# Kernel tuning notes

Measured on AMD Instinct MI355X. Metric: run time of the kernel, lower is better.

The kernel has to match this reference:

```python
import jax, jax.numpy as jnp
from jax import lax
import numpy as np

D_MODEL = 1024
BATCH = 8
SEQ = 4096
DEPTH = 4

HEAD_DIM = 64
N_NSA_HEADS = 8
N_NSA_KV = 2
NSA_GROUP = N_NSA_HEADS // N_NSA_KV
N_FOX_HEADS = 8
MIX_WIDTH = (N_NSA_HEADS + N_FOX_HEADS) * HEAD_DIM
N_BRANCH = 3
CMP_LEN = 32
CMP_STRIDE = 16
CMP_HIDDEN = 256
SEL_BLOCK = 64
SEL_TOPK = 16
WINDOW = 512
Q_BLOCK = 128
SEL_Q_BLOCK = 32
ROPE_THETA = 500000.0
ROPE_DIMS = HEAD_DIM // 4
D_FF = 4 * D_MODEL
NORM_EPS = 1e-6
NEG_INF = -1e30
FORCED_SCORE = 1e4
NSA_Q_COLS = N_NSA_HEADS * HEAD_DIM
KV_COLS = N_NSA_KV * HEAD_DIM
NSA_GATE_COLS = N_NSA_HEADS * N_BRANCH
FOX_COLS = N_FOX_HEADS * HEAD_DIM
FOX_F_COLS = N_FOX_HEADS
COL_SIZES = (NSA_Q_COLS, KV_COLS, KV_COLS, KV_COLS, KV_COLS, KV_COLS, KV_COLS, NSA_GATE_COLS, FOX_COLS, FOX_COLS, FOX_COLS, FOX_F_COLS)
IN_COLS = NSA_Q_COLS + 6 * KV_COLS + NSA_GATE_COLS + 3 * FOX_COLS + FOX_F_COLS


def _rms_norm(x, g):
    xf = x.astype(jnp.float32)
    y = xf * lax.rsqrt(jnp.mean(xf * xf, axis=-1, keepdims=True) + NORM_EPS)
    return (y * g.astype(jnp.float32)).astype(x.dtype)


def _partial_rope(x, pos):
    half = ROPE_DIMS // 2
    inv_freq = ROPE_THETA ** (-jnp.arange(half, dtype=jnp.float32) * 2.0 / ROPE_DIMS)
    ang = pos.astype(jnp.float32)[:, None] * inv_freq[None, :]
    cos, sin = jnp.cos(ang), jnp.sin(ang)
    xf = x.astype(jnp.float32)
    x1, x2 = xf[..., :half], xf[..., half:ROPE_DIMS]
    out = jnp.concatenate([x1 * cos - x2 * sin, x1 * sin + x2 * cos, xf[..., ROPE_DIMS:]], axis=-1)
    return out.astype(x.dtype)


def _masked_softmax(s, mask):
    return jax.nn.softmax(jnp.where(mask, s, NEG_INF), axis=-1)


def _unblock(t, axis):
    t = jnp.moveaxis(t, 0, axis)
    shp = t.shape
    return t.reshape(shp[:axis] + (shp[axis] * shp[axis + 1],) + shp[axis + 2:])


def _importance_map(seq):
    n_cmp = (seq - CMP_LEN) // CMP_STRIDE + 1
    n_sel = seq // SEL_BLOCK
    cs = np.arange(n_cmp)[:, None] * CMP_STRIDE
    ss = np.arange(n_sel)[None, :] * SEL_BLOCK
    overlap = np.clip(np.minimum(cs + CMP_LEN, ss + SEL_BLOCK) - np.maximum(cs, ss), 0, None)
    return jnp.asarray(overlap / CMP_LEN, dtype=jnp.float32)


def _compress(kv, pos_emb, w1, b1, w2, b2):
    b, g, s, d = kv.shape
    r = CMP_LEN // CMP_STRIDE
    n_chunk = s // CMP_STRIDE
    n_cmp = n_chunk - r + 1
    chunks = kv.reshape(b, g, n_chunk, CMP_STRIDE, d)
    blocks = jnp.concatenate([chunks[:, :, j:j + n_cmp] for j in range(r)], axis=3)
    blocks = (blocks + pos_emb).reshape(b, g, n_cmp, CMP_LEN * d)
    hid = jax.nn.gelu(blocks @ w1 + b1)
    return hid @ w2 + b2


def _nsa_mixer(q, k_c, v_c, k_s, v_s, k_w, v_w, gate_logits, gate_bias,
               pos_k, w1_k, b1_k, w2_k, b2_k, pos_v, w1_v, b1_v, w2_v, b2_v):
    b, s, _, d = q.shape
    pos = jnp.arange(s)
    scale = HEAD_DIM ** -0.5
    q = q.reshape(b, s, N_NSA_KV, NSA_GROUP, d).transpose(0, 2, 3, 1, 4)
    q_rot = _partial_rope(q, pos)
    k_c, v_c, k_s, v_s, k_w, v_w = (t.transpose(0, 2, 1, 3) for t in (k_c, v_c, k_s, v_s, k_w, v_w))
    kc = _compress(k_c, pos_k, w1_k, b1_k, w2_k, b2_k)
    vc = _compress(v_c, pos_v, w1_v, b1_v, w2_v, b2_v)
    n_cmp = kc.shape[2]
    cmp_end = jnp.arange(n_cmp) * CMP_STRIDE + CMP_LEN - 1
    imp_map = _importance_map(s)
    n_sel = s // SEL_BLOCK
    top_k = min(SEL_TOPK, n_sel)
    k_s_rot = _partial_rope(k_s, pos)
    pad = ((0, 0), (0, 0), (WINDOW, 0), (0, 0))
    k_w_pad = jnp.pad(_partial_rope(k_w, pos), pad)
    v_w_pad = jnp.pad(v_w, pad)
    blk = jnp.arange(n_sel)

    def block_fn(i):
        q0 = i * Q_BLOCK
        qpos = q0 + jnp.arange(Q_BLOCK)
        qp = lax.dynamic_slice_in_dim(q, q0, Q_BLOCK, axis=3)
        qr = lax.dynamic_slice_in_dim(q_rot, q0, Q_BLOCK, axis=3)
        sc = jnp.einsum('bghqd,bgnd->bghqn', qp, kc).astype(jnp.float32) * scale
        mc = cmp_end[None, :] <= qpos[:, None]
        pc = _masked_softmax(sc, mc) * mc
        o_cmp = jnp.einsum('bghqn,bgnd->bghqd', pc.astype(vc.dtype), vc)
        imp = jnp.einsum('bghqn,nj->bgqj', pc, imp_map)
        cur = qpos // SEL_BLOCK
        valid = blk[None, :] * SEL_BLOCK <= qpos[:, None]
        forced = (blk[None, :] == 0) | (blk[None, :] == cur[:, None]) | (blk[None, :] == cur[:, None] - 1)
        score = jnp.where(forced, FORCED_SCORE, jnp.where(valid, imp, -1.0))
        _, idx = lax.top_k(score, top_k)
        kw = lax.dynamic_slice_in_dim(k_w_pad, q0, WINDOW + Q_BLOCK, axis=2)
        vw = lax.dynamic_slice_in_dim(v_w_pad, q0, WINDOW + Q_BLOCK, axis=2)
        kpos = q0 - WINDOW + jnp.arange(WINDOW + Q_BLOCK)
        mw = (kpos[None, :] <= qpos[:, None]) & (kpos[None, :] > qpos[:, None] - WINDOW) & (kpos[None, :] >= 0)
        sw = jnp.einsum('bghqd,bgkd->bghqk', qr, kw).astype(jnp.float32) * scale
        pw = _masked_softmax(sw, mw)
        o_win = jnp.einsum('bghqk,bgkd->bghqd', pw.astype(vw.dtype), vw)
        return o_cmp, o_win, idx

    o_cmp, o_win, sel_idx = lax.map(block_fn, jnp.arange(s // Q_BLOCK))
    o_cmp = _unblock(o_cmp, 3)
    o_win = _unblock(o_win, 3)
    sel_idx = _unblock(sel_idx, 2)

    kb = k_s_rot.reshape(b, N_NSA_KV, n_sel, SEL_BLOCK, d)
    vb = v_s.reshape(b, N_NSA_KV, n_sel, SEL_BLOCK, d)
    gather = jax.vmap(jax.vmap(lambda blocks, ix: blocks[ix]))
    n_keys = top_k * SEL_BLOCK

    def sel_fn(c):
        q0 = c * SEL_Q_BLOCK
        qpos = q0 + jnp.arange(SEL_Q_BLOCK)
        qr = lax.dynamic_slice_in_dim(q_rot, q0, SEL_Q_BLOCK, axis=3)
        ix = lax.dynamic_slice_in_dim(sel_idx, q0, SEL_Q_BLOCK, axis=2)
        kg = gather(kb, ix)
        vg = gather(vb, ix).reshape(b, N_NSA_KV, SEL_Q_BLOCK, n_keys, d)
        kpos = ix[..., None] * SEL_BLOCK + jnp.arange(SEL_BLOCK)
        m = (kpos <= qpos[None, None, :, None, None]).reshape(b, N_NSA_KV, 1, SEL_Q_BLOCK, n_keys)
        ss = jnp.einsum('bghqd,bgqnkd->bghqnk', qr, kg).astype(jnp.float32) * scale
        ps = _masked_softmax(ss.reshape(b, N_NSA_KV, NSA_GROUP, SEL_Q_BLOCK, n_keys), m)
        return jnp.einsum('bghqm,bgqmd->bghqd', ps.astype(vg.dtype), vg)

    o_sel = _unblock(lax.map(sel_fn, jnp.arange(s // SEL_Q_BLOCK)), 3)

    g = jax.nn.sigmoid((gate_logits + gate_bias).astype(jnp.float32)).astype(q.dtype)
    g = g.reshape(b, s, N_NSA_KV, NSA_GROUP, N_BRANCH).transpose(0, 2, 3, 1, 4)
    o = g[..., 0:1] * o_cmp + g[..., 1:2] * o_sel + g[..., 2:3] * o_win
    return o.transpose(0, 3, 1, 2, 4).reshape(b, s, N_NSA_HEADS * d)


def _fox_mixer(q, k, v, f_logits, f_bias):
    b, s, h, d = q.shape
    scale = HEAD_DIM ** -0.5
    q, k, v = (t.transpose(0, 2, 1, 3) for t in (q, k, v))
    log_f = jax.nn.log_sigmoid(f_logits.astype(jnp.float32) + f_bias.astype(jnp.float32))
    cum = jnp.cumsum(log_f, axis=1).transpose(0, 2, 1)
    outs = []
    for i in range(s // Q_BLOCK):
        q0, q1 = i * Q_BLOCK, (i + 1) * Q_BLOCK
        logits = (jnp.einsum('bhqd,bhkd->bhqk', q[:, :, q0:q1], k[:, :, :q1]).astype(jnp.float32) * scale
                  + cum[:, :, q0:q1, None] - cum[:, :, None, :q1])
        mask = jnp.arange(q1)[None, :] <= jnp.arange(q0, q1)[:, None]
        p = _masked_softmax(logits, mask)
        outs.append(jnp.einsum('bhqk,bhkd->bhqd', p.astype(v.dtype), v[:, :, :q1]))
    o = jnp.concatenate(outs, axis=2)
    return o.transpose(0, 2, 1, 3).reshape(b, s, h * d)


def setup_inputs(seed: int = 0) -> dict:
    key = jax.random.key(seed)
    ks = jax.random.split(key, 22)
    f32 = jnp.float32
    nrm = lambda k, shape, fan_in: jax.random.normal(k, shape, f32) * (fan_in ** -0.5)
    small = lambda k, shape, sc: sc * jax.random.normal(k, shape, f32)
    gain = lambda k: 1.0 + 0.05 * jax.random.normal(k, (DEPTH, D_MODEL), f32)
    cmp_in = CMP_LEN * HEAD_DIM
    return {
        "x": jax.random.normal(ks[0], (BATCH, SEQ, D_MODEL), f32),
        "w_in": nrm(ks[1], (DEPTH, D_MODEL, IN_COLS), D_MODEL),
        "b_nsa_gate": small(ks[2], (DEPTH, NSA_GATE_COLS), 0.01),
        "b_forget": jax.random.uniform(ks[3], (DEPTH, N_FOX_HEADS), f32, minval=1.0, maxval=6.0),
        "cmp_pos_k": small(ks[4], (DEPTH, CMP_LEN, HEAD_DIM), 0.1),
        "cmp_w1_k": nrm(ks[5], (DEPTH, cmp_in, CMP_HIDDEN), cmp_in),
        "cmp_b1_k": small(ks[6], (DEPTH, CMP_HIDDEN), 0.01),
        "cmp_w2_k": nrm(ks[7], (DEPTH, CMP_HIDDEN, HEAD_DIM), CMP_HIDDEN),
        "cmp_b2_k": small(ks[8], (DEPTH, HEAD_DIM), 0.01),
        "cmp_pos_v": small(ks[9], (DEPTH, CMP_LEN, HEAD_DIM), 0.1),
        "cmp_w1_v": nrm(ks[10], (DEPTH, cmp_in, CMP_HIDDEN), cmp_in),
        "cmp_b1_v": small(ks[11], (DEPTH, CMP_HIDDEN), 0.01),
        "cmp_w2_v": nrm(ks[12], (DEPTH, CMP_HIDDEN, HEAD_DIM), CMP_HIDDEN),
        "cmp_b2_v": small(ks[13], (DEPTH, HEAD_DIM), 0.01),
        "w_out": nrm(ks[14], (DEPTH, MIX_WIDTH, D_MODEL), MIX_WIDTH),
        "w_up": nrm(ks[15], (DEPTH, D_MODEL, D_FF), D_MODEL),
        "w_down": nrm(ks[16], (DEPTH, D_FF, D_MODEL), D_FF),
        "g_pre_mix": gain(ks[17]),
        "g_post_mix": gain(ks[18]),
        "g_pre_mlp": gain(ks[19]),
# ... rest of the reference not shown
```

## Files before the change

kernel.hip:

```cpp
#include <hip/hip_runtime.h>
#include <hip/hip_cooperative_groups.h>
#include <cstdio>
#include <cstdint>
namespace cg = cooperative_groups;
namespace pg8 {
#define PG8_LAS __attribute__((address_space(3)))
typedef unsigned short bf16_t;
typedef short bf16x8 __attribute__((ext_vector_type(8)));
typedef float f32x4 __attribute__((ext_vector_type(4)));
typedef unsigned u32x4 __attribute__((ext_vector_type(4)));
constexpr int BM = 256, BK = 64, HALF = 128, HTB = HALF * BK * 2  , STAGE_BYTES = 8 * HTB, NXCD = 8, WGM = 8;

__host__ __device__ __forceinline__ int lds_byte(int r, int c) { const int st = (r >> 4) * 2 + (c >> 5), rr = r & 15, cc = c & 31, ob = rr * 64 + cc * 2; return st * 1024 + (ob ^ (((ob >> 9) & 1) << 5)); }
__host__ __device__ __forceinline__ void stage_rc(int b, int& R, int& C) { const int st = b / 1024, sb = b % 1024, swz = sb ^ (((sb >> 9) & 1) << 5); R = (st >> 1) * 16 + swz / 64; C = (st & 1) * 32 + (swz % 64) / 2; }
__host__ __device__ __forceinline__ int perm32(int rho) { const int n = rho >> 4, i = rho & 15; return 8 * (i >> 2) + 4 * n + (i & 3); }

struct Unit { int pm, pn; };
struct Gemm { const bf16_t* A; const bf16_t* Bt; int M, N, K, lda; };

struct StaticOrder {
    int nM, nN, nwg, G, c;
    __host__ __device__ void init(int M, int N, int G_, int c_) { nM = M / BM; nN = N / BM; nwg = nM * nN; G = G_; c = c_; }
    __host__ __device__ bool next(int i, Unit& u) const {
        const long L = (long)i * G + c; if (L >= nwg) return false;
// ... 310 lines not shown
        else if (hc < 12) emit<1, bj>(acc, u, wr, wc, fr, fq, hc, dl);
        else if (hc < 16) emit<2, bj>(acc, u, wr, wc, fr, fq, hc, dl);
        else if (hc < 24) emit<3, bj>(acc, u, wr, wc, fr, fq, hc, dl);
        else if (hc < 32) emit<4, bj>(acc, u, wr, wc, fr, fq, hc, dl);
        else if (hc == 32 && wc == 0) emit<5, bj>(acc, u, wr, wc, fr, fq, hc, dl);
    }
    __device__ __forceinline__ void operator()(const f32x4 (&acc)[2][2][4][2], const Unit& u, int wr, int wc, int fr, int fq) const {
        asm volatile("" : "+v"(fr), "+v"(fq));
        half<0>(acc, u, wr, wc, fr, fq);
        half<1>(acc, u, wr, wc, fr, fq);
    }
};
struct RangeOrder {
    int nM, nN, G, cc;
    __device__ void init(int M, int N, int G_, int c, int c0) { nM = M / BM; nN = N / BM; G = G_; cc = ((c - c0) % G_ + G_) % G_; }
    __device__ bool next(int i, Unit& u) const { const long L = (long)i * G + cc; if (L >= (long)nM * nN) return false; u.pm = (int)(L % nM); u.pn = (int)(L / nM); return true; }
    __device__ __forceinline__ void a_ready(const Unit&) const {}
    __device__ __forceinline__ void done(const Unit&) const {}
};
}

namespace att {
typedef float f32x2_t __attribute__((ext_vector_type(2)));
typedef __bf16 bf16x2_t __attribute__((ext_vector_type(2)));
constexpr int KROW = 144, TILEB = 64 * KROW;
constexpr int L_K = 0, L_V = 2 * TILEB, L_CK = 4 * TILEB, L_SELM = L_CK + 512, L_UNIT = L_SELM + 512, L_TOPK = L_UNIT + 64, L_IMP = 40960, L_END = L_IMP + 65536;
static_assert(L_TOPK + 2048 <= L_IMP && L_END <= 131072, "attention LDS map");
#define NEG_INF_F (-__builtin_inff())
__device__ __forceinline__ unsigned cvtpk(float lo, float hi) { f32x2_t v = {lo, hi}; bf16x2_t b = __builtin_convertvector(v, bf16x2_t); return __builtin_bit_cast(unsigned, b); }
__device__ __forceinline__ float hmax(float v) { auto rr = __builtin_amdgcn_permlane32_swap(__float_as_uint(v), __float_as_uint(v), false, false); return fmaxf(__uint_as_float(rr[0]), __uint_as_float(rr[1])); }
__device__ __forceinline__ float hsum(float v) { auto rr = __builtin_amdgcn_permlane32_swap(__float_as_uint(v), __float_as_uint(v), false, false); return __uint_as_float(rr[0]) + __uint_as_float(rr[1]); }
#define MFMA32(a, b, c) __builtin_amdgcn_mfma_f32_32x32x16_bf16((a), (b), (c), 0, 0, 0)

struct St { float m, l; f32x16 o0, o1; };
__device__ __forceinline__ void st_init(St& s) { s.m = -1e30f; s.l = 0.f; s.o0 = (f32x16){}; s.o1 = (f32x16){}; }

template <bool FOXB>
__device__ __forceinline__ void tile_qk(f32x16& s0, f32x16& s1, lptr kb, lptr ck, const bf16x8 (&qf)[4], int koff, int hh) {
    s0 = (f32x16){}; s1 = (f32x16){};
#pragma unroll
    for (int d0 = 0; d0 < 4; ++d0) {
        const bf16x8 a0 = *(const LAS bf16x8*)(kb + koff + d0 * 32);
        const bf16x8 a1 = *(const LAS bf16x8*)(kb + koff + 32 * KROW + d0 * 32);
        s0 = MFMA32(a0, qf[d0], s0); s1 = MFMA32(a1, qf[d0], s1);
    }
    if (FOXB) {
#pragma unroll
        for (int g = 0; g < 4; ++g) {
            const f32x4 c0 = *(const LAS f32x4*)(ck + 64 * hh + 16 * g), c1 = *(const LAS f32x4*)(ck + 128 + 64 * hh + 16 * g);
#pragma unroll
            for (int e = 0; e < 4; ++e) { s0[4 * g + e] -= c0[e]; s1[4 * g + e] -= c1[e]; }
        }
    }
}
__device__ __forceinline__ void tile_mask(f32x16& s0, f32x16& s1, int thr_le, int thr_gt, int hh) {
    const int b0 = 16 * hh;
#pragma unroll
    for (int r = 0; r < 16; ++r) {
        const int k0 = b0 + r, k1 = b0 + 32 + r;
        s0[r] = (k0 <= thr_le && k0 > thr_gt) ? s0[r] : NEG_INF_F;
        s1[r] = (k1 <= thr_le && k1 > thr_gt) ? s1[r] : NEG_INF_F;
    }
}
__device__ __forceinline__ void tile_softmax_pv(f32x16& s0, f32x16& s1, St& st, lptr vb, int voff) {
    float mx = fmaxf(s0[0], s1[0]);
#pragma unroll
    for (int r = 1; r < 16; ++r) mx = fmaxf(mx, fmaxf(s0[r], s1[r]));
    mx = hmax(mx);
    const float mn = fmaxf(st.m, mx), alpha = __builtin_amdgcn_exp2f(st.m - mn);
    st.m = mn;
    float rs = 0.f;
#pragma unroll
    for (int r = 0; r < 16; ++r) { s0[r] = __builtin_amdgcn_exp2f(s0[r] - mn); s1[r] = __builtin_amdgcn_exp2f(s1[r] - mn); rs += s0[r] + s1[r]; }
    st.l = st.l * alpha + rs;
    if (__any(alpha != 1.f)) { st.o0 *= alpha; st.o1 *= alpha; }
#pragma unroll
    for (int kbk = 0; kbk < 2; ++kbk)
#pragma unroll
        for (int s = 0; s < 2; ++s) {
            u32x4 pw;
            if (kbk == 0) { pw.x = cvtpk(s0[8 * s], s0[8 * s + 1]); pw.y = cvtpk(s0[8 * s + 2], s0[8 * s + 3]); pw.z = cvtpk(s0[8 * s + 4], s0[8 * s + 5]); pw.w = cvtpk(s0[8 * s + 6], s0[8 * s + 7]); }
            else          { pw.x = cvtpk(s1[8 * s], s1[8 * s + 1]); pw.y = cvtpk(s1[8 * s + 2], s1[8 * s + 3]); pw.z = cvtpk(s1[8 * s + 4], s1[8 * s + 5]); pw.w = cvtpk(s1[8 * s + 6], s1[8 * s + 7]); }
            const bf16x8 p = __builtin_bit_cast(bf16x8, pw);
            const bf16x8 a0 = *(const LAS bf16x8*)(vb + voff + kbk * 64 + s * 16);
            const bf16x8 a1 = *(const LAS bf16x8*)(vb + voff + 32 * KROW + kbk * 64 + s * 16);
            st.o0 = MFMA32(a0, p, st.o0); st.o1 = MFMA32(a1, p, st.o1);
        }
}
__device__ __forceinline__ void tile_imp(const f32x16& s0, const f32x16& s1, float m, float minv, int thr, int t, lptr impw, int r32, int hh) {
#pragma unroll
    for (int kbk = 0; kbk < 2; ++kbk) {
        float p[16];
#pragma unroll
        for (int r = 0; r < 16; ++r) { const float sv = kbk ? s1[r] : s0[r]; const int kl = 32 * kbk + 16 * hh + r; p[r] = (kl <= thr) ? __builtin_amdgcn_exp2f(sv - m) * minv : 0.f; }
        f32x4 add;
        add[0] = p[0] + p[1] + p[2] + 0.5f * p[3];
        add[1] = p[4] + p[5] + p[6] + 0.5f * p[7] + 0.5f * p[3];
        add[2] = p[8] + p[9] + p[10] + 0.5f * p[11] + 0.5f * p[7];
        add[3] = p[12] + p[13] + p[14] + 0.5f * p[15] + 0.5f * p[11];
        const float carry = 0.5f * p[15];
        const int j0 = 16 * t + 8 * kbk + 4 * hh;
        LAS f32x4* ip = (LAS f32x4*)(impw + (r32 * 64 + j0) * 4);
        f32x4 cur = *ip; cur += add; *ip = cur;
        asm volatile("s_waitcnt lgkmcnt(0)" ::: "memory");
        if (j0 + 4 < 64) { LAS float* cp = (LAS float*)(impw + (r32 * 64 + j0 + 4) * 4); const float c = *cp; *cp = c + carry; }
        asm volatile("s_waitcnt lgkmcnt(0)" ::: "memory");
    }
}

struct TP { const bf16_t* Kg; int kstride; const bf16_t* Vg; size_t vstride; const float* cum; int pt, ql, td, nmaxq; unsigned long long selm; float minv; lptr impw; };
enum { M_FOX = 0, M_WIN = 1, M_SEL = 2, M_CMPA = 3, M_CMPB = 4 };

template <int MODE>
__device__ __forceinline__ void run_tiles(lptr lds, unsigned long long tilemask, const TP& P, const bf16x8 (&qf)[4], St& st, int tid, int lane) {
    const int r32 = lane & 31, hh = lane >> 5;
    const int pi = (r32 & 3) | (((r32 >> 3) & 1) << 2) | (((r32 >> 4) & 1) << 3) | (((r32 >> 2) & 1) << 4);
    const int koff = pi * KROW + 16 * hh, voff = r32 * KROW + 32 * hh;
    const int srow = tid >> 3, sch = tid & 7;
    const bf16_t* kg = P.Kg + (size_t)srow * P.kstride + sch * 8;
    const bf16_t* vg = P.Vg + (size_t)srow * P.vstride + sch * 8;
    const int soff = srow * KROW + sch * 16;
    unsigned long long rem = tilemask;
    int t = __builtin_ctzll(rem); rem &= rem - 1ull;
    int buf = 0;
    {
        const u32x4 kr = *(const u32x4*)(kg + (size_t)(64 * t) * P.kstride);
        const u32x4 vr = *(const u32x4*)(vg + 64 * t);
        float cr = 0.f; if (MODE == M_FOX && tid < 64) cr = P.cum[64 * t + tid];
        *(LAS u32x4*)(lds + L_K + soff) = kr; *(LAS u32x4*)(lds + L_V + soff) = vr;
        if (MODE == M_FOX && tid < 64) *(LAS float*)(lds + L_CK + tid * 4) = cr;
    }
    __syncthreads();
    for (;;) {
        const bool more = rem != 0ull;
        const int tn = more ? __builtin_ctzll(rem) : 0;
        rem &= rem - 1ull;
        u32x4 kr = (u32x4){0u, 0u, 0u, 0u}, vr = kr; float cr = 0.f;
        if (more) {
            kr = *(const u32x4*)(kg + (size_t)(64 * tn) * P.kstride);
            vr = *(const u32x4*)(vg + 64 * tn);
            if (MODE == M_FOX && tid < 64) cr = P.cum[64 * tn + tid];
        }
        {
            lptr kb = lds + L_K + buf * TILEB, vb = lds + L_V + buf * TILEB, ck = lds + L_CK + buf * 256;
            f32x16 s0, s1;
            if (MODE == M_FOX) {
                if (t <= P.td) {
                    tile_qk<true>(s0, s1, kb, ck, qf, koff, hh);
                    if (t == P.td) tile_mask(s0, s1, P.ql, -1, hh);
                    tile_softmax_pv(s0, s1, st, vb, voff);
                }
            } else if (MODE == M_WIN) {
                tile_qk<false>(s0, s1, kb, ck, qf, koff, hh);
                if (t == P.pt) tile_mask(s0, s1, P.ql, -1, hh);
                else if (t == P.pt - 8) tile_mask(s0, s1, 63, P.ql, hh);
                tile_softmax_pv(s0, s1, st, vb, voff);
            } else if (MODE == M_SEL) {
                const int bit = (int)((P.selm >> t) & 1ull);
                if (__any(bit)) {
                    tile_qk<false>(s0, s1, kb, ck, qf, koff, hh);
                    const int thr = bit ? ((t == P.pt) ? P.ql : 63) : -1;
                    if (__any(thr != 63)) tile_mask(s0, s1, thr, -1, hh);
                    tile_softmax_pv(s0, s1, st, vb, voff);
                }
            } else if (MODE == M_CMPA) {
                int thr = P.nmaxq - 64 * t; thr = thr < -1 ? -1 : (thr > 63 ? 63 : thr);
                tile_qk<false>(s0, s1, kb, ck, qf, koff, hh);
                tile_mask(s0, s1, thr, -1, hh);
                tile_softmax_pv(s0, s1, st, vb, voff);
            } else {
                int thr = P.nmaxq - 64 * t; thr = thr < -1 ? -1 : (thr > 63 ? 63 : thr);
                tile_qk<false>(s0, s1, kb, ck, qf, koff, hh);
                tile_imp(s0, s1, st.m, P.minv, thr, t, P.impw, r32, hh);
            }
        }
        if (more) {
            const int nb = buf ^ 1;
            *(LAS u32x4*)(lds + L_K + nb * TILEB + soff) = kr; *(LAS u32x4*)(lds + L_V + nb * TILEB + soff) = vr;
            if (MODE == M_FOX && tid < 64) *(LAS float*)(lds + L_CK + nb * 256 + tid * 4) = cr;
        }
        __syncthreads();
        if (!more) break;
        t = tn; buf ^= 1;
    }
}

__device__ __forceinline__ void load_q(bf16x8 (&qf)[4], const bf16_t* qrow, int hh) {
#pragma unroll
    for (int d0 = 0; d0 < 4; ++d0) qf[d0] = *(const bf16x8*)(qrow + d0 * 16 + hh * 8);
}
__device__ __forceinline__ void store_o(bf16_t* op, const f32x16& a0, const f32x16& a1, int hh) {
#pragma unroll
    for (int g = 0; g < 4; ++g) {
        u32x2 w0, w1;
        w0.x = cvtpk(a0[4 * g], a0[4 * g + 1]); w0.y = cvtpk(a0[4 * g + 2], a0[4 * g + 3]);
        w1.x = cvtpk(a1[4 * g], a1[4 * g + 1]); w1.y = cvtpk(a1[4 * g + 2], a1[4 * g + 3]);
        *(u32x2*)(op + 8 * g + 4 * hh) = w0; *(u32x2*)(op + 32 + 8 * g + 4 * hh) = w1;
    }
}


__device__ __forceinline__ void accl_set(lptr aw, const f32x16& o0, const f32x16& o1, float sc, int r32, int hh) {
#pragma unroll
    for (int g = 0; g < 4; ++g) {
        const f32x4 a = (f32x4){o0[4 * g], o0[4 * g + 1], o0[4 * g + 2], o0[4 * g + 3]} * sc;
        const f32x4 b = (f32x4){o1[4 * g], o1[4 * g + 1], o1[4 * g + 2], o1[4 * g + 3]} * sc;
// ... 144 lines not shown
        const unsigned k = *(const LAS unsigned*)(lds + L_UNIT);
        __syncthreads();
        if (k >= 2048u) break;
        const unsigned code = g_order.u[k];
        if (code & 0x8000u) nsa_unit(lds, B, (int)(code & 15u) >> 1, (int)(code & 1u), (int)((code >> 4) & 63u), tid, lane, w);
        else fox_unit(lds, B, (int)(code & 63u) >> 3, (int)(code & 7u), (int)((code >> 6) & 15u), tid, lane, w);
    }
}
}

__device__ __forceinline__ unsigned f2bf(float f) { unsigned u = __builtin_bit_cast(unsigned, f); return (u + 0x7fffu + ((u >> 16) & 1u)) >> 16; }
__device__ __forceinline__ unsigned pk2(float lo, float hi) { return f2bf(lo) | (f2bf(hi) << 16); }
__device__ __forceinline__ float wave_sum(float v) {
#pragma unroll
    for (int o = 1; o < 64; o <<= 1) v += __shfl_xor(v, o);
    return v;
}
__device__ __forceinline__ void tr_item(const float* W, int ldw, int srccol, int ncols, bf16_t* WT, int dstrow, int K, LAS float* scr, int item, int lane) {
    const int nblk = (ncols + 31) >> 5, kb = item / nblk, nb = item % nblk, k0 = 64 * kb, n0 = 32 * nb;
    const int nvalid = (ncols - n0) < 32 ? (ncols - n0) : 32;
    const int cl = lane & 31;
#pragma unroll 8
    for (int i = 0; i < 32; ++i) { const int kk = 2 * i + (lane >> 5); scr[kk * 33 + cl] = (cl < nvalid) ? W[(size_t)(k0 + kk) * ldw + srccol + n0 + cl] : 0.f; }
    asm volatile("s_waitcnt lgkmcnt(0)" ::: "memory");
    const int c = lane & 7;
#pragma unroll
    for (int j = 0; j < 4; ++j) {
        const int n = (lane >> 3) + 8 * j; const LAS float* s = scr + (8 * c) * 33 + n;
        u32x4 o; o.x = pk2(s[0 * 33], s[1 * 33]); o.y = pk2(s[2 * 33], s[3 * 33]); o.z = pk2(s[4 * 33], s[5 * 33]); o.w = pk2(s[6 * 33], s[7 * 33]);
        if (n < nvalid) *(u32x4*)(WT + (size_t)(dstrow + n0 + n) * K + k0 + 8 * c) = o;
    }
    asm volatile("s_waitcnt lgkmcnt(0)" ::: "memory");
}
__device__ __forceinline__ void norm_rows(const float* xin, const float* Y, const float* gpost, float* xout, bf16_t* HB, const float* gpre, int gw, int ngw, int lane) {
    for (int row = gw; row < T_TOK; row += ngw) {
        const f32x4* xr = (const f32x4*)(xin + (size_t)row * DM) + lane;
        f32x4 v[4];
#pragma unroll
        for (int j = 0; j < 4; ++j) v[j] = xr[64 * j];
        if (Y) {
            const f32x4* yr = (const f32x4*)(Y + (size_t)row * DM) + lane;
            f32x4 y[4]; float s = 0.f;
#pragma unroll
            for (int j = 0; j < 4; ++j) { y[j] = yr[64 * j]; s += (y[j].x * y[j].x + y[j].y * y[j].y) + (y[j].z * y[j].z + y[j].w * y[j].w); }
            const float rstd = 1.0f / sqrtf(wave_sum(s) * (1.f / DM) + NORM_EPS);
#pragma unroll
            for (int j = 0; j < 4; ++j) { const f32x4 gg = *((const f32x4*)gpost + 64 * j + lane); v[j] += y[j] * rstd * gg; }
        }
        if (xout) {
            f32x4* xo = (f32x4*)(xout + (size_t)row * DM) + lane;
#pragma unroll
            for (int j = 0; j < 4; ++j) xo[64 * j] = v[j];
        }
        if (HB) {
            float s = 0.f;
#pragma unroll
            for (int j = 0; j < 4; ++j) s += (v[j].x * v[j].x + v[j].y * v[j].y) + (v[j].z * v[j].z + v[j].w * v[j].w);
            const float rstd = 1.0f / sqrtf(wave_sum(s) * (1.f / DM) + NORM_EPS);
            u32x2* ho = (u32x2*)(HB + (size_t)row * DM) + lane;
#pragma unroll
            for (int j = 0; j < 4; ++j) { const f32x4 gg = *((const f32x4*)gpre + 64 * j + lane); const f32x4 o = v[j] * rstd * gg; u32x2 w; w.x = pk2(o.x, o.y); w.y = pk2(o.z, o.w); ho[64 * j] = w; }
        }
    }
}

struct Args { const float* in[21]; float* out; unsigned char* ws; };
enum { I_X = 0, I_WIN, I_BGATE, I_BFORGET, I_POSK, I_W1K, I_B1K, I_W2K, I_B2K, I_POSV, I_W1V, I_B1V, I_W2V, I_B2V, I_WOUT, I_WUP, I_WDN, I_GPREMIX, I_GPOSTMIX, I_GPREMLP, I_GPOSTMLP };


#define CAS __attribute__((address_space(4)))
__device__ __forceinline__ const float* argp(int i) {
    const CAS char* kp = (const CAS char*)__builtin_amdgcn_kernarg_segment_ptr();
    asm volatile("" : "+s"(kp));
    return *(const float* const CAS*)(kp + 8 * i);
}
#define ARG(i) argp(i)
#define PHASE_PTRS() int tid = threadIdx.x; asm volatile("" : "+v"(tid)); const int lane = tid & 63, wave = __builtin_amdgcn_readfirstlane(tid >> 6); const int G = gridDim.x, bx = blockIdx.x; const int gw = bx * 8 + wave, NGW = G * 8; (void)lane; (void)gw; (void)NGW; \
    unsigned char* ws = (unsigned char*)argp(22); float* X = (float*)argp(21); (void)X; \
    bf16_t* WA = (bf16_t*)(ws + WS_WA); bf16_t* WB = (bf16_t*)(ws + WS_WB); bf16_t* WO = (bf16_t*)(ws + WS_WO); bf16_t* WUP = (bf16_t*)(ws + WS_WUP); bf16_t* WDN = (bf16_t*)(ws + WS_WDN); \
    bf16_t* W1K = (bf16_t*)(ws + WS_W1K); bf16_t* W1V = (bf16_t*)(ws + WS_W1V); bf16_t* W2K = (bf16_t*)(ws + WS_W2K); bf16_t* W2V = (bf16_t*)(ws + WS_W2V); \
    float* C1 = (float*)(ws + WS_C1); float* ROPE = (float*)(ws + WS_ROPE); \
    bf16_t* HB = (bf16_t*)(ws + WS_HB); float* Y = (float*)(ws + WS_Y); \
    bf16_t* QN = (bf16_t*)(ws + WS_QN); bf16_t* QR = (bf16_t*)(ws + WS_QR); bf16_t* FQ = (bf16_t*)(ws + WS_FQ); bf16_t* FK = (bf16_t*)(ws + WS_FK); \
    bf16_t* KS = (bf16_t*)(ws + WS_KS); bf16_t* KW = (bf16_t*)(ws + WS_KW); bf16_t* KC = (bf16_t*)(ws + WS_KC); bf16_t* VC = (bf16_t*)(ws + WS_VC); bf16_t* VT = (bf16_t*)(ws + WS_VT); \
    bf16_t* U = (bf16_t*)(ws + WS_U); \
    float* GATES = (float*)(ws + WS_GATES); float* LOGF = (float*)(ws + WS_LOGF); float* CUM = (float*)(ws + WS_CUM); \
    bf16_t* KCC = (bf16_t*)(ws + WS_KCC); bf16_t* VCCT = (bf16_t*)(ws + WS_VCCT); bf16_t* HIDK = (bf16_t*)(ws + WS_HIDK); bf16_t* HIDV = (bf16_t*)(ws + WS_HIDV); \
    unsigned* ctl = (unsigned*)(ws + WS_CTL); \
    (void)WA; (void)WB; (void)WO; (void)WUP; (void)WDN; (void)W1K; (void)W1V; (void)W2K; (void)W2V; (void)C1; (void)ROPE; (void)HB; (void)Y; (void)QN; (void)QR; (void)FQ; (void)FK; (void)KS; (void)KW; (void)KC; (void)VC; (void)VT; (void)U; (void)GATES; (void)LOGF; (void)CUM; (void)KCC; (void)VCCT; (void)HIDK; (void)HIDV; (void)ctl

__global__ void __launch_bounds__(512, 2) mega_fwd(Args a) {
    extern __shared__ __attribute__((aligned(16))) unsigned char lds_raw[];
    lptr lds = (lptr)lds_raw;
    cg::grid_group grid = cg::this_grid();

    {
        unsigned char* ws0 = (unsigned char*)argp(22);
        float* ROPE0 = (float*)(ws0 + WS_ROPE);
        const int gt = blockIdx.x * 512 + threadIdx.x;
        if (gt < 4096 * 8) {
            const int pos = gt >> 3, i = gt & 7;
            const float inv = powf(500000.f, -(float)i * 0.125f);
            const float ang = (float)pos * inv;
            ROPE0[gt * 2] = (float)cos((double)ang); ROPE0[gt * 2 + 1] = (float)sin((double)ang);
        }
    }
#pragma unroll 1
    for (int l = 0; l < NLAYER; ++l) {
        {
            PHASE_PTRS();
            const float* w_in = ARG(I_WIN) + (size_t)l * DM * WIN_COLS;
            const float* w_out = ARG(I_WOUT) + (size_t)l * DM * DM;
            const float* w_up = ARG(I_WUP) + (size_t)l * DM * DFF;
            const float* w_dn = ARG(I_WDN) + (size_t)l * DFF * DM;
            const float* w1k = ARG(I_W1K) + (size_t)l * 2048 * 256; const float* w1v = ARG(I_W1V) + (size_t)l * 2048 * 256;
// ... 37 lines not shown
                const float* w1 = kv ? w1v : w1k;
                const float* b1 = (kv ? ARG(I_B1V) : ARG(I_B1K)) + (size_t)l * 256;
                float s = 0.f;
#pragma unroll 8
                for (int k = 256 * kc; k < 256 * kc + 256; ++k) s += pos[k] * w1[(size_t)k * 256 + j];
                LAS float* red = (LAS float*)(lds + 81920);
                red[tid] = s;
                __syncthreads();
                if (tid < 64) { float tot = b1[j]; for (int q = 0; q < 8; ++q) tot += red[q * 64 + tid]; C1[kv * 256 + j] = tot; }
                __syncthreads();
            }
            if (l == 0) norm_rows(ARG(I_X), nullptr, nullptr, X, HB, ARG(I_GPREMIX), gw, NGW, lane);
            else norm_rows(X, Y, ARG(I_GPOSTMLP) + (size_t)(l - 1) * DM, X, HB, ARG(I_GPREMIX) + (size_t)l * DM, gw, NGW, lane);
        }
        grid.sync();
        {
            PHASE_PTRS();
            pg8::Gemm g{HB, WA, T_TOK, NA, DM, DM}; pg8::StaticOrder S; S.init(T_TOK, NA, G, bx);
            pg8::EpiIn E{ws, ARG(I_BGATE) + l * 24, ARG(I_BFORGET) + l * 8};
            pg8::gemm_phase<pg8::EpiIn, pg8::StaticOrder, true, true>(lds, g, S, E);
            pg8::Gemm g2{WB, HB, NB, T_TOK, DM, DM}; pg8::StaticOrder S2; S2.init(NB, T_TOK, G, bx);
            pg8::EpiStoreBf16<0> E2{VT, (size_t)T_TOK, nullptr};
            pg8::gemm_phase<pg8::EpiStoreBf16<0>, pg8::StaticOrder, true, true>(lds, g2, S2, E2);
        }
        grid.sync();
        {
            PHASE_PTRS();
            pg8::Gemm gk{KC, W1K, 4096, 256, 2048, 1024}; pg8::RangeOrder Sk; Sk.init(4096, 256, G, bx, 0);
            pg8::EpiStoreBf16<2> Ek{HIDK, 256, C1};
            pg8::gemm_phase<pg8::EpiStoreBf16<2>, pg8::RangeOrder, false, true>(lds, gk, Sk, Ek);
            pg8::Gemm gv{VC, W1V, 4096, 256, 2048, 1024}; pg8::RangeOrder Sv; Sv.init(4096, 256, G, bx, 16 % G);
            pg8::EpiStoreBf16<2> Ev{HIDV, 256, C1 + 256};
            pg8::gemm_phase<pg8::EpiStoreBf16<2>, pg8::RangeOrder, false, true>(lds, gv, Sv, Ev);
            if (wave == 0) {
                for (int task = ((bx - 32) % G + G) % G; task < 64; task += G) {
                    const int b = task >> 3, h = task & 7;
                    const float* lf = LOGF + ((size_t)b * SEQ + 64 * lane) * 8 + h;
                    double s = 0.0;
                    for (int i = 0; i < 64; ++i) s += (double)lf[i * 8];
                    double pre = s;
#pragma unroll
                    for (int o = 1; o < 64; o <<= 1) { const double up = __shfl_up(pre, o); if (lane >= o) pre += up; }
                    double run = pre - s;
                    float* co = CUM + (size_t)task * SEQ + 64 * lane;
                    for (int i = 0; i < 64; ++i) { run += (double)lf[i * 8]; co[i] = (float)run * LOG2E; }
                }
            }
        }
        grid.sync();
        {
            PHASE_PTRS();
            pg8::Gemm gk{HIDK, W2K, 4096, 256, 256, 256}; pg8::RangeOrder Sk; Sk.init(4096, 256, G, bx, 0);
            pg8::EpiCmp2 Ek{KCC, ARG(I_B2K) + l * 64, 0};
            pg8::gemm_phase<pg8::EpiCmp2, pg8::RangeOrder, false, true>(lds, gk, Sk, Ek);
            pg8::Gemm gv{HIDV, W2V, 4096, 256, 256, 256}; pg8::RangeOrder Sv; Sv.init(4096, 256, G, bx, 16 % G);
            pg8::EpiCmp2 Ev{VCCT, ARG(I_B2V) + l * 64, 1};
            pg8::gemm_phase<pg8::EpiCmp2, pg8::RangeOrder, false, true>(lds, gv, Sv, Ev);
        }
        grid.sync();
        {
            PHASE_PTRS();
            att::Bufs B{QN, QR, FQ, FK, KS, KW, VT, KCC, VCCT, GATES, CUM, HB};
            att::attention_phase(lds, B, ctl + 64 * l, tid, lane, wave);
        }
        grid.sync();
        {
            PHASE_PTRS();
            pg8::Gemm g{HB, WO, T_TOK, DM, DM, DM}; pg8::StaticOrder S; S.init(T_TOK, DM, G, bx);
            pg8::EpiStoreF32 E{Y, (size_t)DM};
            pg8::gemm_phase<pg8::EpiStoreF32, pg8::StaticOrder, true, true>(lds, g, S, E);
        }
        grid.sync();
        { PHASE_PTRS(); norm_rows(X, Y, ARG(I_GPOSTMIX) + (size_t)l * DM, X, HB, ARG(I_GPREMLP) + (size_t)l * DM, gw, NGW, lane); }
        grid.sync();
        {
            PHASE_PTRS();
            pg8::Gemm g{HB, WUP, T_TOK, DFF, DM, DM}; pg8::StaticOrder S; S.init(T_TOK, DFF, G, bx);
            pg8::EpiStoreBf16<1> E{U, (size_t)DFF, nullptr};
            pg8::gemm_phase<pg8::EpiStoreBf16<1>, pg8::StaticOrder, true, true>(lds, g, S, E);
        }
        grid.sync();
        {
            PHASE_PTRS();
            pg8::Gemm g{U, WDN, T_TOK, DM, DFF, DFF}; pg8::StaticOrder S; S.init(T_TOK, DM, G, bx);
            pg8::EpiStoreF32 E{Y, (size_t)DM};
            pg8::gemm_phase<pg8::EpiStoreF32, pg8::StaticOrder, true, true>(lds, g, S, E);
        }
        grid.sync();
    }
    { PHASE_PTRS(); norm_rows(X, Y, ARG(I_GPOSTMLP) + (size_t)(NLAYER - 1) * DM, X, nullptr, nullptr, gw, NGW, lane); }
}

extern "C" void kernel_launch(void* const* d_in, const int* in_sizes, int n_in, void* d_out, int out_size, void* d_ws, size_t ws_size, hipStream_t stream) {
    static int grid = 0;
    if (grid == 0) {
        if (n_in != 21 || out_size != T_TOK * DM || ws_size < WS_END) { fprintf(stderr, "kernel_launch: unexpected shapes (n_in %d out %d ws %zu)\n", n_in, out_size, ws_size); grid = -1; return; }
        int dev = 0, cus = 0, per_cu = 0;
        hipGetDevice(&dev);
        hipDeviceGetAttribute(&cus, hipDeviceAttributeMultiprocessorCount, dev);
        if (hipFuncSetAttribute((const void*)mega_fwd, hipFuncAttributeMaxDynamicSharedMemorySize, LDS_BYTES) != hipSuccess) { fprintf(stderr, "kernel_launch: hipFuncSetAttribute failed\n"); grid = -1; return; }
        if (hipOccupancyMaxActiveBlocksPerMultiprocessor(&per_cu, (const void*)mega_fwd, 512, LDS_BYTES) != hipSuccess || per_cu < 1) { fprintf(stderr, "kernel_launch: occupancy query gives %d\n", per_cu); per_cu = 1; }
        (void)hipGetLastError();
        grid = cus * 1;
        if (grid < 64) grid = 64;
    }
    if (grid < 0) return;
    hipMemsetAsync((char*)d_ws + WS_CTL, 0, 4096, stream);
    Args a{};
    for (int i = 0; i < 21; ++i) a.in[i] = (const float*)d_in[i];
    a.out = (float*)d_out; a.ws = (unsigned char*)d_ws;
    void* args[] = {&a};
    hipError_t e = hipLaunchCooperativeKernel((const void*)mega_fwd, dim3(grid), dim3(512), args, LDS_BYTES, stream);
    if (e != hipSuccess) fprintf(stderr, "cooperative launch failed: %s (grid %d)\n", hipGetErrorString(e), grid);
}
```

Baseline: 8.133 ms.

## Lazy softmax rescaling, descending FoX tiles, bf16 GEMM outputs, parallel cumsum

Attention's online softmax now rescales lazily. The running max is folded into the QK MFMA accumulator init, and the output is rescaled only when a tile max exceeds a threshold, which removes per-tile subtract and rescale work. FoX tiles are walked in descending order so the largest scores come first. Selection masking moves into a per-lane keep flag. The out-projection and down-projection GEMMs now write bf16 instead of fp32 to halve residual-path traffic, and the forget-gate cumulative sum is spread across all waves with an LDS prefix. Risks include reduced precision in the residual branch outputs and overflow headroom limited by the rescale threshold.

```diff
diff --git a/kernel.hip b/kernel.hip
--- a/kernel.hip
+++ b/kernel.hip
@@ -366,18 +366,20 @@
 __device__ __forceinline__ float hsum(float v) { auto rr = __builtin_amdgcn_permlane32_swap(__float_as_uint(v), __float_as_uint(v), false, false); return __uint_as_float(rr[0]) + __uint_as_float(rr[1]); }
 #define MFMA32(a, b, c) __builtin_amdgcn_mfma_f32_32x32x16_bf16((a), (b), (c), 0, 0, 0)
 
-struct St { float m, l; f32x16 o0, o1; };
-__device__ __forceinline__ void st_init(St& s) { s.m = -1e30f; s.l = 0.f; s.o0 = (f32x16){}; s.o1 = (f32x16){}; }
+constexpr float RESC_THR = 8.f;
+struct St { float mhat, thr, l; f32x16 negm, o0, o1; };
+__device__ __forceinline__ void st_init(St& s) { s.mhat = 0.f; s.thr = -1e30f; s.l = 0.f; s.negm = (f32x16){}; s.o0 = (f32x16){}; s.o1 = (f32x16){}; }
 
 template <bool FOXB>
-__device__ __forceinline__ void tile_qk(f32x16& s0, f32x16& s1, lptr kb, lptr ck, const bf16x8 (&qf)[4], int koff, int hh) {
-    s0 = (f32x16){}; s1 = (f32x16){};
+__device__ __forceinline__ void tile_qk(f32x16& s0, f32x16& s1, const f32x16& cinit, lptr kb, lptr ck, const bf16x8 (&qf)[4], int koff, int hh) {
 #pragma unroll
     for (int d0 = 0; d0 < 4; ++d0) {
         const bf16x8 a0 = *(const LAS bf16x8*)(kb + koff + d0 * 32);
         const bf16x8 a1 = *(const LAS bf16x8*)(kb + koff + 32 * KROW + d0 * 32);
-        s0 = MFMA32(a0, qf[d0], s0); s1 = MFMA32(a1, qf[d0], s1);
-    }
+        if (d0 == 0) { s0 = MFMA32(a0, qf[0], cinit); s1 = MFMA32(a1, qf[0], cinit); }
+        else { s0 = MFMA32(a0, qf[d0], s0); s1 = MFMA32(a1, qf[d0], s1); }
+    }
+    __builtin_amdgcn_sched_barrier(0);
     if (FOXB) {
 #pragma unroll
         for (int g = 0; g < 4; ++g) {
@@ -388,26 +390,43 @@
     }
 }
 __device__ __forceinline__ void tile_mask(f32x16& s0, f32x16& s1, int thr_le, int thr_gt, int hh) {
-    const int b0 = 16 * hh;
+    const int tl = thr_le - 16 * hh, tg = thr_gt - 16 * hh;
 #pragma unroll
     for (int r = 0; r < 16; ++r) {
-        const int k0 = b0 + r, k1 = b0 + 32 + r;
-        s0[r] = (k0 <= thr_le && k0 > thr_gt) ? s0[r] : NEG_INF_F;
-        s1[r] = (k1 <= thr_le && k1 > thr_gt) ? s1[r] : NEG_INF_F;
-    }
-}
-__device__ __forceinline__ void tile_softmax_pv(f32x16& s0, f32x16& s1, St& st, lptr vb, int voff) {
-    float mx = fmaxf(s0[0], s1[0]);
-#pragma unroll
-    for (int r = 1; r < 16; ++r) mx = fmaxf(mx, fmaxf(s0[r], s1[r]));
-    mx = hmax(mx);
-    const float mn = fmaxf(st.m, mx), alpha = __builtin_amdgcn_exp2f(st.m - mn);
-    st.m = mn;
+        s0[r] = (r <= tl && r > tg) ? s0[r] : NEG_INF_F;
+        s1[r] = (r + 32 <= tl && r + 32 > tg) ? s1[r] : NEG_INF_F;
+    }
+}
+template <bool LANEMASK>
+__device__ __forceinline__ void tile_softmax_pv(f32x16& s0, f32x16& s1, St& st, lptr vb, int voff, bool keep) {
+    float ma = __builtin_fmaxf(__builtin_fmaxf(s0[0], s0[1]), s1[0]), mb = __builtin_fmaxf(__builtin_fmaxf(s0[2], s0[3]), s1[1]);
+    ma = __builtin_fmaxf(__builtin_fmaxf(ma, s1[2]), s1[3]);
+#pragma unroll
+    for (int r = 4; r < 16; r += 4) {
+        ma = __builtin_fmaxf(__builtin_fmaxf(ma, s0[r]), s0[r + 1]); mb = __builtin_fmaxf(__builtin_fmaxf(mb, s0[r + 2]), s0[r + 3]);
+        ma = __builtin_fmaxf(__builtin_fmaxf(ma, s1[r]), s1[r + 1]); mb = __builtin_fmaxf(__builtin_fmaxf(mb, s1[r + 2]), s1[r + 3]);
+    }
+    float mx = hmax(__builtin_fmaxf(ma, mb));
+    if (LANEMASK) mx = keep ? mx : NEG_INF_F;
+    const bool need = mx > st.thr;
+    if (__any(need)) {
+        const float dl = need ? mx : 0.f;
+        const float f = (need && st.thr > -1e29f) ? __builtin_amdgcn_exp2f(-dl) : 1.f;
+        st.mhat += dl;
+#pragma unroll
+        for (int r = 0; r < 16; ++r) { s0[r] -= dl; s1[r] -= dl; }
+        st.l *= f; st.o0 *= f; st.o1 *= f;
+        const float nm = -st.mhat;
+#pragma unroll
+        for (int r = 0; r < 16; ++r) st.negm[r] = nm;
+        st.thr = need ? RESC_THR : st.thr;
+    }
     float rs = 0.f;
 #pragma unroll
-    for (int r = 0; r < 16; ++r) { s0[r] = __builtin_amdgcn_exp2f(s0[r] - mn); s1[r] = __builtin_amdgcn_exp2f(s1[r] - mn); rs += s0[r] + s1[r]; }
-    st.l = st.l * alpha + rs;
-    if (__any(alpha != 1.f)) { st.o0 *= alpha; st.o1 *= alpha; }
+    for (int r = 0; r < 16; ++r) { s0[r] = __builtin_amdgcn_exp2f(s0[r]); s1[r] = __builtin_amdgcn_exp2f(s1[r]); rs += s0[r] + s1[r]; }
+    if (LANEMASK) rs = keep ? rs : 0.f;
+    st.l += rs;
+    __builtin_amdgcn_sched_barrier(0);
 #pragma unroll
     for (int kbk = 0; kbk < 2; ++kbk)
 #pragma unroll
@@ -415,18 +434,19 @@
             u32x4 pw;
             if (kbk == 0) { pw.x = cvtpk(s0[8 * s], s0[8 * s + 1]); pw.y = cvtpk(s0[8 * s + 2], s0[8 * s + 3]); pw.z = cvtpk(s0[8 * s + 4], s0[8 * s + 5]); pw.w = cvtpk(s0[8 * s + 6], s0[8 * s + 7]); }
             else          { pw.x = cvtpk(s1[8 * s], s1[8 * s + 1]); pw.y = cvtpk(s1[8 * s + 2], s1[8 * s + 3]); pw.z = cvtpk(s1[8 * s + 4], s1[8 * s + 5]); pw.w = cvtpk(s1[8 * s + 6], s1[8 * s + 7]); }
+            if (LANEMASK) { pw.x = keep ? pw.x : 0u; pw.y = keep ? pw.y : 0u; pw.z = keep ? pw.z : 0u; pw.w = keep ? pw.w : 0u; }
             const bf16x8 p = __builtin_bit_cast(bf16x8, pw);
             const bf16x8 a0 = *(const LAS bf16x8*)(vb + voff + kbk * 64 + s * 16);
             const bf16x8 a1 = *(const LAS bf16x8*)(vb + voff + 32 * KROW + kbk * 64 + s * 16);
             st.o0 = MFMA32(a0, p, st.o0); st.o1 = MFMA32(a1, p, st.o1);
         }
 }
-__device__ __forceinline__ void tile_imp(const f32x16& s0, const f32x16& s1, float m, float minv, int thr, int t, lptr impw, int r32, int hh) {
+__device__ __forceinline__ void tile_imp(const f32x16& s0, const f32x16& s1, float minv, int thr, int t, lptr impw, int r32, int hh) {
 #pragma unroll
     for (int kbk = 0; kbk < 2; ++kbk) {
         float p[16];
 #pragma unroll
-        for (int r = 0; r < 16; ++r) { const float sv = kbk ? s1[r] : s0[r]; const int kl = 32 * kbk + 16 * hh + r; p[r] = (kl <= thr) ? __builtin_amdgcn_exp2f(sv - m) * minv : 0.f; }
+        for (int r = 0; r < 16; ++r) { const float sv = kbk ? s1[r] : s0[r]; p[r] = (32 * kbk + r <= thr - 16 * hh) ? __builtin_amdgcn_exp2f(sv) * minv : 0.f; }
         f32x4 add;
         add[0] = p[0] + p[1] + p[2] + 0.5f * p[3];
         add[1] = p[4] + p[5] + p[6] + 0.5f * p[7] + 0.5f * p[3];
@@ -454,8 +474,10 @@
     const bf16_t* kg = P.Kg + (size_t)srow * P.kstride + sch * 8;
     const bf16_t* vg = P.Vg + (size_t)srow * P.vstride + sch * 8;
     const int soff = srow * KROW + sch * 16;
+    constexpr bool DESC = (MODE == M_FOX);
     unsigned long long rem = tilemask;
-    int t = __builtin_ctzll(rem); rem &= rem - 1ull;
+    int t;
+    if (DESC) { t = 63 - __builtin_clzll(rem); rem &= ~(1ull << t); } else { t = __builtin_ctzll(rem); rem &= rem - 1ull; }
     int buf = 0;
     {
         const u32x4 kr = *(const u32x4*)(kg + (size_t)(64 * t) * P.kstride);
@@ -467,8 +489,8 @@
     __syncthreads();
     for (;;) {
         const bool more = rem != 0ull;
-        const int tn = more ? __builtin_ctzll(rem) : 0;
-        rem &= rem - 1ull;
+        int tn = 0;
+        if (more) { if (DESC) { tn = 63 - __builtin_clzll(rem); rem &= ~(1ull << tn); } else { tn = __builtin_ctzll(rem); rem &= rem - 1ull; } }
         u32x4 kr = (u32x4){0u, 0u, 0u, 0u}, vr = kr; float cr = 0.f;
         if (more) {
             kr = *(const u32x4*)(kg + (size_t)(64 * tn) * P.kstride);
@@ -480,32 +502,31 @@
             f32x16 s0, s1;
             if (MODE == M_FOX) {
                 if (t <= P.td) {
-                    tile_qk<true>(s0, s1, kb, ck, qf, koff, hh);
+                    tile_qk<true>(s0, s1, st.negm, kb, ck, qf, koff, hh);
                     if (t == P.td) tile_mask(s0, s1, P.ql, -1, hh);
-                    tile_softmax_pv(s0, s1, st, vb, voff);
+                    tile_softmax_pv<false>(s0, s1, st, vb, voff, true);
                 }
             } else if (MODE == M_WIN) {
-                tile_qk<false>(s0, s1, kb, ck, qf, koff, hh);
+                tile_qk<false>(s0, s1, st.negm, kb, ck, qf, koff, hh);
                 if (t == P.pt) tile_mask(s0, s1, P.ql, -1, hh);
                 else if (t == P.pt - 8) tile_mask(s0, s1, 63, P.ql, hh);
-                tile_softmax_pv(s0, s1, st, vb, voff);
+                tile_softmax_pv<false>(s0, s1, st, vb, voff, true);
             } else if (MODE == M_SEL) {
                 const int bit = (int)((P.selm >> t) & 1ull);
                 if (__any(bit)) {
-                    tile_qk<false>(s0, s1, kb, ck, qf, koff, hh);
-                    const int thr = bit ? ((t == P.pt) ? P.ql : 63) : -1;
-                    if (__any(thr != 63)) tile_mask(s0, s1, thr, -1, hh);
-                    tile_softmax_pv(s0, s1, st, vb, voff);
+                    tile_qk<false>(s0, s1, st.negm, kb, ck, qf, koff, hh);
+                    if (t == P.pt) tile_mask(s0, s1, P.ql, -1, hh);
+                    tile_softmax_pv<true>(s0, s1, st, vb, voff, bit != 0);
                 }
             } else if (MODE == M_CMPA) {
                 int thr = P.nmaxq - 64 * t; thr = thr < -1 ? -1 : (thr > 63 ? 63 : thr);
-                tile_qk<false>(s0, s1, kb, ck, qf, koff, hh);
+                tile_qk<false>(s0, s1, st.negm, kb, ck, qf, koff, hh);
                 tile_mask(s0, s1, thr, -1, hh);
-                tile_softmax_pv(s0, s1, st, vb, voff);
+                tile_softmax_pv<false>(s0, s1, st, vb, voff, true);
             } else {
                 int thr = P.nmaxq - 64 * t; thr = thr < -1 ? -1 : (thr > 63 ? 63 : thr);
-                tile_qk<false>(s0, s1, kb, ck, qf, koff, hh);
-                tile_imp(s0, s1, st.m, P.minv, thr, t, P.impw, r32, hh);
+                tile_qk<false>(s0, s1, st.negm, kb, ck, qf, koff, hh);
+                tile_imp(s0, s1, P.minv, thr, t, P.impw, r32, hh);
             }
         }
         if (more) {
@@ -716,17 +737,17 @@
     }
     asm volatile("s_waitcnt lgkmcnt(0)" ::: "memory");
 }
-__device__ __forceinline__ void norm_rows(const float* xin, const float* Y, const float* gpost, float* xout, bf16_t* HB, const float* gpre, int gw, int ngw, int lane) {
+__device__ __forceinline__ void norm_rows(const float* xin, const bf16_t* Y, const float* gpost, float* xout, bf16_t* HB, const float* gpre, int gw, int ngw, int lane) {
     for (int row = gw; row < T_TOK; row += ngw) {
         const f32x4* xr = (const f32x4*)(xin + (size_t)row * DM) + lane;
         f32x4 v[4];
 #pragma unroll
         for (int j = 0; j < 4; ++j) v[j] = xr[64 * j];
         if (Y) {
-            const f32x4* yr = (const f32x4*)(Y + (size_t)row * DM) + lane;
+            const u32x2* yr = (const u32x2*)(Y + (size_t)row * DM) + lane;
             f32x4 y[4]; float s = 0.f;
 #pragma unroll
-            for (int j = 0; j < 4; ++j) { y[j] = yr[64 * j]; s += (y[j].x * y[j].x + y[j].y * y[j].y) + (y[j].z * y[j].z + y[j].w * y[j].w); }
+            for (int j = 0; j < 4; ++j) { const u32x2 yb = yr[64 * j]; y[j] = (f32x4){__uint_as_float(yb.x << 16), __uint_as_float(yb.x & 0xffff0000u), __uint_as_float(yb.y << 16), __uint_as_float(yb.y & 0xffff0000u)}; s += (y[j].x * y[j].x + y[j].y * y[j].y) + (y[j].z * y[j].z + y[j].w * y[j].w); }
             const float rstd = 1.0f / sqrtf(wave_sum(s) * (1.f / DM) + NORM_EPS);
 #pragma unroll
             for (int j = 0; j < 4; ++j) { const f32x4 gg = *((const f32x4*)gpost + 64 * j + lane); v[j] += y[j] * rstd * gg; }
@@ -764,7 +785,7 @@
     bf16_t* WA = (bf16_t*)(ws + WS_WA); bf16_t* WB = (bf16_t*)(ws + WS_WB); bf16_t* WO = (bf16_t*)(ws + WS_WO); bf16_t* WUP = (bf16_t*)(ws + WS_WUP); bf16_t* WDN = (bf16_t*)(ws + WS_WDN); \
     bf16_t* W1K = (bf16_t*)(ws + WS_W1K); bf16_t* W1V = (bf16_t*)(ws + WS_W1V); bf16_t* W2K = (bf16_t*)(ws + WS_W2K); bf16_t* W2V = (bf16_t*)(ws + WS_W2V); \
     float* C1 = (float*)(ws + WS_C1); float* ROPE = (float*)(ws + WS_ROPE); \
-    bf16_t* HB = (bf16_t*)(ws + WS_HB); float* Y = (float*)(ws + WS_Y); \
+    bf16_t* HB = (bf16_t*)(ws + WS_HB); bf16_t* Y = (bf16_t*)(ws + WS_Y); \
     bf16_t* QN = (bf16_t*)(ws + WS_QN); bf16_t* QR = (bf16_t*)(ws + WS_QR); bf16_t* FQ = (bf16_t*)(ws + WS_FQ); bf16_t* FK = (bf16_t*)(ws + WS_FK); \
     bf16_t* KS = (bf16_t*)(ws + WS_KS); bf16_t* KW = (bf16_t*)(ws + WS_KW); bf16_t* KC = (bf16_t*)(ws + WS_KC); bf16_t* VC = (bf16_t*)(ws + WS_VC); bf16_t* VT = (bf16_t*)(ws + WS_VT); \
     bf16_t* U = (bf16_t*)(ws + WS_U); \
@@ -868,19 +889,29 @@
             pg8::Gemm gv{VC, W1V, 4096, 256, 2048, 1024}; pg8::RangeOrder Sv; Sv.init(4096, 256, G, bx, 16 % G);
             pg8::EpiStoreBf16<2> Ev{HIDV, 256, C1 + 256};
             pg8::gemm_phase<pg8::EpiStoreBf16<2>, pg8::RangeOrder, false, true>(lds, gv, Sv, Ev);
-            if (wave == 0) {
-                for (int task = ((bx - 32) % G + G) % G; task < 64; task += G) {
-                    const int b = task >> 3, h = task & 7;
-                    const float* lf = LOGF + ((size_t)b * SEQ + 64 * lane) * 8 + h;
-                    double s = 0.0;
-                    for (int i = 0; i < 64; ++i) s += (double)lf[i * 8];
-                    double pre = s;
-#pragma unroll
-                    for (int o = 1; o < 64; o <<= 1) { const double up = __shfl_up(pre, o); if (lane >= o) pre += up; }
-                    double run = pre - s;
-                    float* co = CUM + (size_t)task * SEQ + 64 * lane;
-                    for (int i = 0; i < 64; ++i) { run += (double)lf[i * 8]; co[i] = (float)run * LOG2E; }
-                }
+            for (int task = ((bx - 32) % G + G) % G; task < 64; task += G) {
+                const int b = task >> 3, h = task & 7;
+                const float* lf = LOGF + ((size_t)b * SEQ + 8 * tid) * 8 + h;
+                float v[8]; double s = 0.0;
+#pragma unroll
+                for (int i = 0; i < 8; ++i) { v[i] = lf[i * 8]; s += (double)v[i]; }
+                double inc = s;
+#pragma unroll
+                for (int o = 1; o < 64; o <<= 1) { const double up = __shfl_up(inc, o); if (lane >= o) inc += up; }
+                LAS double* wsum = (LAS double*)(lds + 1024);
+                if (lane == 63) wsum[wave] = inc;
+                __syncthreads();
+                double base = 0.0;
+                for (int q = 0; q < wave; ++q) base += wsum[q];
+                double run = base + inc - s;
+                f32x4 o0, o1;
+#pragma unroll
+                for (int i = 0; i < 4; ++i) { run += (double)v[i]; o0[i] = (float)run * LOG2E; }
+#pragma unroll
+                for (int i = 0; i < 4; ++i) { run += (double)v[4 + i]; o1[i] = (float)run * LOG2E; }
+                float* co = CUM + (size_t)task * SEQ + 8 * tid;
+                *(f32x4*)co = o0; *(f32x4*)(co + 4) = o1;
+                __syncthreads();
             }
         }
         grid.sync();
@@ -903,8 +934,8 @@
         {
             PHASE_PTRS();
             pg8::Gemm g{HB, WO, T_TOK, DM, DM, DM}; pg8::StaticOrder S; S.init(T_TOK, DM, G, bx);
-            pg8::EpiStoreF32 E{Y, (size_t)DM};
-            pg8::gemm_phase<pg8::EpiStoreF32, pg8::StaticOrder, true, true>(lds, g, S, E);
+            pg8::EpiStoreBf16<0> E{Y, (size_t)DM, nullptr};
+            pg8::gemm_phase<pg8::EpiStoreBf16<0>, pg8::StaticOrder, true, true>(lds, g, S, E);
         }
         grid.sync();
         { PHASE_PTRS(); norm_rows(X, Y, ARG(I_GPOSTMIX) + (size_t)l * DM, X, HB, ARG(I_GPREMLP) + (size_t)l * DM, gw, NGW, lane); }
@@ -919,8 +950,8 @@
         {
             PHASE_PTRS();
             pg8::Gemm g{U, WDN, T_TOK, DM, DFF, DFF}; pg8::StaticOrder S; S.init(T_TOK, DM, G, bx);
-            pg8::EpiStoreF32 E{Y, (size_t)DM};
-            pg8::gemm_phase<pg8::EpiStoreF32, pg8::StaticOrder, true, true>(lds, g, S, E);
+            pg8::EpiStoreBf16<0> E{Y, (size_t)DM, nullptr};
+            pg8::gemm_phase<pg8::EpiStoreBf16<0>, pg8::StaticOrder, true, true>(lds, g, S, E);
         }
         grid.sync();
     }
```

Result: faster. 7.641 ms (-6.1%).
